# Kernel tuning notes

Hardware: AMD Instinct MI355X
Metric: run time of the kernel (lower is better)

## Reference

```python
import jax
import jax.numpy as jnp
from jax import lax

D_MODEL = 2048
BATCH = 2
SEQ = 16384
DEPTH = 2

N_A_LAYERS = DEPTH // 2
N_B_LAYERS = DEPTH - N_A_LAYERS
RMS_EPS = 1e-6

RET_HEADS = 8
RET_QK_DIM = D_MODEL // RET_HEADS
RET_V_DIM = 2 * RET_QK_DIM
RET_CHUNK = 128
ROPE_BASE = 10000.0
RET_PROJ = 2 * RET_HEADS * RET_QK_DIM + 2 * RET_HEADS * RET_V_DIM

NSA_Q_HEADS = 16
NSA_KV_HEADS = 4
NSA_GROUP = NSA_Q_HEADS // NSA_KV_HEADS
NSA_HEAD_DIM = 128
N_BRANCH = 3
CMP_BLOCK = 32
CMP_STRIDE = 16
CMP_HIDDEN = 256
SLC_BLOCK = 64
SLC_TOPK = 16
WIN = 512
NSA_Q_BLOCK = 64
CMP_RATIO = CMP_BLOCK // CMP_STRIDE
SLC_RATIO = SLC_BLOCK // CMP_STRIDE
NSA_Q_PROJ = NSA_Q_HEADS * NSA_HEAD_DIM + N_BRANCH * NSA_Q_HEADS
NSA_KV_PROJ = 2 * N_BRANCH * NSA_KV_HEADS * NSA_HEAD_DIM
NEG = -1e30
SEL_FORCE = 1e30

D_FF = 4096
CONV_W = 3


def rmsnorm(x, gain):
    xf = x.astype(jnp.float32)
    y = xf * lax.rsqrt(jnp.mean(xf * xf, axis=-1, keepdims=True) + RMS_EPS)
    return (y * gain.astype(jnp.float32)).astype(x.dtype)


def rotary(x, pos):
    half = x.shape[-1] // 2
    freqs = ROPE_BASE ** (-jnp.arange(half, dtype=jnp.float32) / half)
    ang = pos[:, None] * freqs[None, :]
    cos = jnp.cos(ang)[None, :, None, :]
    sin = jnp.sin(ang)[None, :, None, :]
    x1 = x[..., :half].astype(jnp.float32)
    x2 = x[..., half:].astype(jnp.float32)
    return jnp.concatenate([x1 * cos - x2 * sin, x1 * sin + x2 * cos], axis=-1).astype(x.dtype)


def retention(xn, w_in, gn_gain, w_out):
    B, S, _ = xn.shape
    H, dk, dv, C = RET_HEADS, RET_QK_DIM, RET_V_DIM, RET_CHUNK
    nC = S // C
    proj = xn @ w_in
    q, k, v, g = jnp.split(proj, [H * dk, 2 * H * dk, 2 * H * dk + H * dv], axis=-1)
    pos = jnp.arange(S, dtype=jnp.float32)
    q = rotary(q.reshape(B, S, H, dk), pos)
    k = rotary(k.reshape(B, S, H, dk), pos) * (dk ** -0.5)
    v = v.reshape(B, S, H, dv)

    def chunks(t):
        return t.reshape(B, nC, C, H, t.shape[-1]).transpose(0, 3, 1, 2, 4)

    qc, kc, vc = chunks(q), chunks(k), chunks(v)
    log_gamma = jnp.log(1.0 - 2.0 ** (-5.0 - jnp.arange(H, dtype=jnp.float32)))
    idx = jnp.arange(C, dtype=jnp.float32)
    diff = idx[:, None] - idx[None, :]
    decay_in = jnp.where(diff >= 0, jnp.exp(jnp.maximum(diff, 0.0)[None] * log_gamma[:, None, None]), 0.0)
    scores = jnp.einsum('bhnqd,bhnkd->bhnqk', qc, kc) * decay_in[None, :, None]
    inner = jnp.einsum('bhnqk,bhnke->bhnqe', scores, vc)

    q_decay = jnp.exp((idx[None, :] + 1.0) * log_gamma[:, None])
    k_decay = jnp.exp((C - 1.0 - idx[None, :]) * log_gamma[:, None])
    chunk_decay = jnp.exp(C * log_gamma)

    def step(state, inp):
        q_i, k_i, v_i = inp
        cross = jnp.einsum('bhqd,bhde->bhqe', q_i, state) * q_decay[None, :, :, None]
        state = state * chunk_decay[None, :, None, None] + jnp.einsum(
            'bhkd,bhke->bhde', k_i * k_decay[None, :, :, None], v_i)
        return state, cross

    state0 = jnp.zeros((B, H, dk, dv), jnp.float32)
    xs = (qc.transpose(2, 0, 1, 3, 4), kc.transpose(2, 0, 1, 3, 4), vc.transpose(2, 0, 1, 3, 4))
    _, cross = lax.scan(step, state0, xs)
    out = inner + cross.transpose(1, 2, 0, 3, 4)
    out = out.transpose(0, 2, 3, 1, 4).reshape(B, S, H, dv).astype(jnp.float32)
    mu = jnp.mean(out, axis=-1, keepdims=True)
    var = jnp.mean(jnp.square(out - mu), axis=-1, keepdims=True)
    out = ((out - mu) * lax.rsqrt(var + RMS_EPS)).reshape(B, S, H * dv) * gn_gain.astype(jnp.float32)
    y = jax.nn.silu(g.astype(jnp.float32)) * out
    return y.astype(xn.dtype) @ w_out


def conv_ffn(xn, w_in, conv_w, conv_b, w_out):
    S = xn.shape[1]
    u = xn @ w_in
    up = jnp.pad(u, ((0, 0), (CONV_W - 1, 0), (0, 0)))
    c = conv_b
    for tap in range(CONV_W):
        c = c + up[:, tap:tap + S] * conv_w[tap]
    a, b = jnp.split(c, 2, axis=-1)
    return (jax.nn.silu(a) * b) @ w_out


def compress_blocks(t, pe, w1, w2):
    B, S, H, d = t.shape
    n = S // CMP_STRIDE
    n_cmp = n - CMP_RATIO + 1
    ch = t.reshape(B, n, CMP_STRIDE, H, d)
    blocks = jnp.concatenate([ch[:, r:r + n_cmp] for r in range(CMP_RATIO)], axis=2)
    blocks = blocks + pe[None, None, :, None, :]
    blocks = blocks.transpose(0, 1, 3, 2, 4).reshape(B, n_cmp, H, CMP_BLOCK * d)
    return jax.nn.gelu(blocks @ w1) @ w2


def nsa_shared_kv(hn, w_kv, cmp_pe_k, cmp_w1_k, cmp_w2_k, cmp_pe_v, cmp_w1_v, cmp_w2_v):
    B, S, _ = hn.shape
    kv = (hn @ w_kv).reshape(B, S, 2 * N_BRANCH, NSA_KV_HEADS, NSA_HEAD_DIM)
    k_cmp = compress_blocks(kv[:, :, 0], cmp_pe_k, cmp_w1_k, cmp_w2_k)
    v_cmp = compress_blocks(kv[:, :, 1], cmp_pe_v, cmp_w1_v, cmp_w2_v)
    return (k_cmp, v_cmp, kv[:, :, 2], kv[:, :, 3], kv[:, :, 4], kv[:, :, 5])


def nsa_attention(xn, w_q, w_o, k_cmp, v_cmp, k_slc, v_slc, k_win, v_win):
    B, S, _ = xn.shape
    Hkv, G, d, Qb = NSA_KV_HEADS, NSA_GROUP, NSA_HEAD_DIM, NSA_Q_BLOCK
    proj = xn @ w_q
    q = proj[..., :NSA_Q_HEADS * d].reshape(B, S, Hkv, G, d) * (d ** -0.5)
    gates = jax.nn.sigmoid(proj[..., NSA_Q_HEADS * d:].astype(jnp.float32)).reshape(B, S, Hkv, G, N_BRANCH)
    n_cmp = k_cmp.shape[1]
    n_sel = S // SLC_BLOCK
    top_k = min(SLC_TOPK, n_sel)
    cmp_end = jnp.arange(n_cmp) * CMP_STRIDE + CMP_BLOCK - 1
    ks_blk = k_slc.reshape(B, n_sel, SLC_BLOCK, Hkv, d).transpose(0, 3, 1, 2, 4)
    vs_blk = v_slc.reshape(B, n_sel, SLC_BLOCK, Hkv, d).transpose(0, 3, 1, 2, 4)
    kw_pad = jnp.pad(k_win, ((0, 0), (WIN, 0), (0, 0), (0, 0)))
    vw_pad = jnp.pad(v_win, ((0, 0), (WIN, 0), (0, 0), (0, 0)))
    bi = jnp.arange(B)[:, None, None, None]
    hi = jnp.arange(Hkv)[None, None, :, None]
    j_sel = jnp.arange(n_sel)

    def block(start):
        qb = lax.dynamic_slice_in_dim(q, start, Qb, axis=1)
        gb = lax.dynamic_slice_in_dim(gates, start, Qb, axis=1)
        t = start + jnp.arange(Qb)
        s = jnp.einsum('bqhgd,bchd->bhgqc', qb, k_cmp).astype(jnp.float32)
        m_cmp = cmp_end[None, :] <= t[:, None]
        p_cmp = jax.nn.softmax(jnp.where(m_cmp, s, NEG), axis=-1) * m_cmp
        o_cmp = jnp.einsum('bhgqc,bchd->bqhgd', p_cmp.astype(v_cmp.dtype), v_cmp)
        imp = p_cmp.sum(axis=2)
        imp = jnp.pad(imp, ((0, 0), (0, 0), (0, 0), (CMP_RATIO - 1, CMP_RATIO - 1)))
        p_slc = imp[..., 0:SLC_RATIO * n_sel:SLC_RATIO]
        for r in range(1, SLC_RATIO + CMP_RATIO - 1):
            p_slc = p_slc + imp[..., r:r + SLC_RATIO * n_sel:SLC_RATIO]
        cur = t // SLC_BLOCK
        forced = (j_sel[None, :] == 0) | (j_sel[None, :] == cur[:, None]) | (j_sel[None, :] == cur[:, None] - 1)
        valid = j_sel[None, :] <= cur[:, None]
        sel_score = jnp.where(forced, SEL_FORCE, jnp.where(valid, p_slc, NEG))
        _, idx = lax.top_k(sel_score.transpose(0, 2, 1, 3), top_k)
        kg = ks_blk[bi, hi, idx].reshape(B, Qb, Hkv, top_k * SLC_BLOCK, d)
        vg = vs_blk[bi, hi, idx].reshape(B, Qb, Hkv, top_k * SLC_BLOCK, d)
        tok = (idx[..., None] * SLC_BLOCK + jnp.arange(SLC_BLOCK)).reshape(B, Qb, Hkv, top_k * SLC_BLOCK)
        m_slc = (tok <= t[None, :, None, None])[:, :, :, None, :]
        s = jnp.einsum('bqhgd,bqhkd->bqhgk', qb, kg).astype(jnp.float32)
        p = jax.nn.softmax(jnp.where(m_slc, s, NEG), axis=-1)
        o_slc = jnp.einsum('bqhgk,bqhkd->bqhgd', p.astype(vg.dtype), vg)
        kw = lax.dynamic_slice_in_dim(kw_pad, start, WIN + Qb, axis=1)
        vw = lax.dynamic_slice_in_dim(vw_pad, start, WIN + Qb, axis=1)
        pos = start - WIN + jnp.arange(WIN + Qb)
        m_win = (pos[None, :] <= t[:, None]) & (pos[None, :] > t[:, None] - WIN) & (pos[None, :] >= 0)
        s = jnp.einsum('bqhgd,bkhd->bhgqk', qb, kw).astype(jnp.float32)
        p = jax.nn.softmax(jnp.where(m_win, s, NEG), axis=-1)
        o_win = jnp.einsum('bhgqk,bkhd->bqhgd', p.astype(vw.dtype), vw)
        o = gb[..., 0:1] * o_cmp + gb[..., 1:2] * o_slc + gb[..., 2:3] * o_win
        return o.astype(xn.dtype)

    starts = jnp.arange(S // Qb) * Qb
    out = lax.map(block, starts)
    out = out.transpose(1, 0, 2, 3, 4, 5).reshape(B, S, NSA_Q_HEADS * d)
    return out @ w_o


def setup_inputs(seed: int = 0) -> dict:
    key = jax.random.key(seed)
    ks = jax.random.split(key, 24)
    f32 = jnp.float32
    d = NSA_HEAD_DIM

    def nrm(k, shape, scale):
        return jax.random.normal(k, shape, f32) * scale

    return {
        "x": nrm(ks[0], (BATCH, SEQ, D_MODEL), 1.0),
        "norm_mix_gain": 1.0 + nrm(ks[1], (DEPTH, D_MODEL), 0.02),
        "norm_ffn_gain": 1.0 + nrm(ks[2], (DEPTH, D_MODEL), 0.02),
# ... rest of the reference not shown
```

## Files before the change

### kernel.hip

```cpp
#include <hip/hip_runtime.h>
#include <hip/hip_cooperative_groups.h>
#include <cstdio>
namespace cg = cooperative_groups;

#ifndef MULTI
#define MULTI 0
#endif

#define LAS __attribute__((address_space(3)))
typedef unsigned short bf16_t;
typedef short bf16x8 __attribute__((ext_vector_type(8)));
typedef float f32x4 __attribute__((ext_vector_type(4)));
typedef unsigned u32x2 __attribute__((ext_vector_type(2)));
typedef unsigned u32x4 __attribute__((ext_vector_type(4)));

constexpr int S_ = 16384, D_ = 2048;
constexpr size_t MiB = 1048576;
constexpr size_t OFF_W_RIN = 0, OFF_W_ROUT = 48 * MiB, OFF_W_KV = 64 * MiB, OFF_W_C1K = 76 * MiB, OFF_W_C1V = 78 * MiB,
                 OFF_W_C2K = 80 * MiB, OFF_W_C2V = 80 * MiB + 131072, OFF_W_Q = 81 * MiB, OFF_W_O = 90 * MiB,
                 OFF_W_FIN = 98 * MiB  , OFF_W_FOUT = 162 * MiB  , OFF_ROPE = 194 * MiB, OFF_PEB = 210 * MiB, OFF_BAR = 210 * MiB + 65536, OFF_SS = 210 * MiB + 131072  ,
                 OFF_XN = 211 * MiB, OFF_ACT = 275 * MiB;
constexpr size_t OFF_Q = OFF_ACT, OFF_K = OFF_ACT + 64 * MiB, OFF_KTD = OFF_ACT + 128 * MiB, OFF_VT = OFF_ACT + 192 * MiB,
                 OFF_ST = OFF_ACT + 320 * MiB, OFF_SD = OFF_ACT + 448 * MiB, OFF_Y = OFF_ACT + 512 * MiB, WS_NEED = OFF_ACT + 640 * MiB;
constexpr size_t OFF_U = OFF_ACT, OFF_AB = OFF_ACT + 256 * MiB;
// ... 289 lines not shown
    const char* Q; const char* ST; long dA, dB; bf16_t* Y; int nt;
    __device__ __forceinline__ long nunits() const { return 8 * 64 * 2; }
    __device__ __forceinline__ unsigned rowA(int R) const { return (unsigned)R * 4096u; }
    static constexpr unsigned ldb = 32768u;
    __device__ __forceinline__ void unit(long L, UInfo& u) const { const int pn = (int)L & 1, c = ((int)L >> 1) & 63, h = (int)L >> 7;
        u.a = Q + ((size_t)(c * 256) * 2048 + h * 256) * 2; u.b = ST + ((size_t)(h * 512 + pn * 256) * S_ + c * 256) * 2; u.r0 = c * 256; u.c0 = h * 512 + pn * 256; u.x0 = h; u.x1 = 0; }
    __device__ __forceinline__ size_t aK(int kt) const { return kt < 4 ? (size_t)kt * 128 : (size_t)(dA + (long)(kt - 4) * 128); }
    __device__ __forceinline__ size_t bK(int kt) const { return kt < 4 ? (size_t)kt * 128 : (size_t)(dB + (long)(kt - 4) * 128); }
    __device__ __forceinline__ void epi(const AccT& acc, const UInfo& u, int wr, int wc, int fr, int fq) const {
        const float l2g = log2gamma(u.x0);
#pragma unroll
        EPI_ROWS { const int i = EPI_ROW; const float qd = fexp2((float)(i + 1) * l2g); bf16_t* rp = Y + (size_t)(u.r0 + i) * 4096 + u.c0;
#pragma unroll
            for (int bj = 0; bj < 2; ++bj) { const f32x4 v = acc[ai][bj][m][0] * qd, v2 = acc[ai][bj][m][1] * qd; *(u32x4*)(rp + 128 * bj + 32 * wc + 8 * fq) = (u32x4){pk_bf16(v[0], v[1]), pk_bf16(v[2], v[3]), pk_bf16(v2[0], v2[1]), pk_bf16(v2[2], v2[3])}; } }
    }
};

__device__ __forceinline__ void transpose_job(const float* __restrict__ src, bf16_t* __restrict__ dst, int K, int N, int Npad, int kvperm, LAS float* tile, const float* gain = nullptr) {
    const int tk = K / 64, tn = Npad / 256, ntile = tk * tn; const int tid = ltid();
    for (int t = blockIdx.x; t < ntile; t += gridDim.x) {
        const int k0 = (t % tk) * 64, n0 = (t / tk) * 256;
        { const int r0 = tid >> 6, cc = tid & 63; float v[8][4];
#pragma unroll
          for (int i = 0; i < 8; ++i)
#pragma unroll
              for (int q = 0; q < 4; ++q) { const int n = n0 + cc + 64 * q; v[i][q] = (n < N) ? src[(size_t)(k0 + r0 + 8 * i) * N + n] : 0.f; }
#pragma unroll
          for (int i = 0; i < 8; ++i) { const float gk = gain ? gain[k0 + r0 + 8 * i] : 1.0f;
#pragma unroll
              for (int q = 0; q < 4; ++q) tile[(r0 + 8 * i) * 257 + cc + 64 * q] = v[i][q] * gk; } }
        __syncthreads();
        { const int rr = tid >> 1, c0 = (tid & 1) * 32;
          int n = n0 + rr; if (kvperm) { const int j = n >> 9; const int jp = (j == 3) ? 4 : ((j == 4) ? 3 : j); n = jp * 512 + (n & 511); }
          bf16_t* dp = dst + (size_t)n * K + k0 + c0;
#pragma unroll
          for (int g = 0; g < 4; ++g) { float x[8];
#pragma unroll
              for (int j = 0; j < 8; ++j) x[j] = tile[(c0 + 8 * g + j) * 257 + rr];
              *(u32x4*)(dp + 8 * g) = (u32x4){pk_bf16(x[0], x[1]), pk_bf16(x[2], x[3]), pk_bf16(x[4], x[5]), pk_bf16(x[6], x[7])}; } }
        __syncthreads();
    }
}
__device__ __forceinline__ void prep_phase(CP p, LAS unsigned char* lds) {
    LAS float* tile = (LAS float*)lds; unsigned char* ws = p->ws;
    transpose_job(p->ret_w_in, (bf16_t*)(ws + OFF_W_RIN), 2048, 12288, 12288, 0, tile);
    transpose_job(p->ret_w_out, (bf16_t*)(ws + OFF_W_ROUT), 4096, 2048, 2048, 0, tile);
    transpose_job(p->w_kv, (bf16_t*)(ws + OFF_W_KV), 2048, 3072, 3072, 1, tile, p->kv_gain);
    transpose_job(p->w1_k, (bf16_t*)(ws + OFF_W_C1K), 4096, 256, 256, 0, tile);
    transpose_job(p->w1_v, (bf16_t*)(ws + OFF_W_C1V), 4096, 256, 256, 0, tile);
    transpose_job(p->w2_k, (bf16_t*)(ws + OFF_W_C2K), 256, 128, 256, 0, tile);
    transpose_job(p->w2_v, (bf16_t*)(ws + OFF_W_C2V), 256, 128, 256, 0, tile);
    transpose_job(p->w_q, (bf16_t*)(ws + OFF_W_Q), 2048, 2096, 2304, 0, tile, p->norm_mix + 2048);
    transpose_job(p->w_o, (bf16_t*)(ws + OFF_W_O), 2048, 2048, 2048, 0, tile);
    transpose_job(p->ffn_w_in, (bf16_t*)(ws + OFF_W_FIN), 2048, 8192, 8192, 0, tile, p->norm_ffn);
    transpose_job(p->ffn_w_in + (size_t)2048 * 8192, (bf16_t*)(ws + OFF_W_FIN + 32 * MiB), 2048, 8192, 8192, 0, tile, p->norm_ffn + 2048);
    transpose_job(p->ffn_w_out, (bf16_t*)(ws + OFF_W_FOUT), 4096, 2048, 2048, 0, tile);
    transpose_job(p->ffn_w_out + (size_t)4096 * 2048, (bf16_t*)(ws + OFF_W_FOUT + 16 * MiB), 4096, 2048, 2048, 0, tile);
    { float* ss = (float*)(ws + OFF_SS); for (int i = blockIdx.x * 512 + ltid(); i < 8 * S_; i += gridDim.x * 512) ss[i] = 0.f; }
    { float2* rope = (float2*)(ws + OFF_ROPE); const int gsz = gridDim.x * 512;
      for (int i = blockIdx.x * 512 + ltid(); i < S_ * 128; i += gsz) { const int t = i >> 7, dd = i & 127;
          const float freq = exp2f(-(float)dd * (13.287712379549449f / 128.0f)); const double rev = (double)t * (double)freq * 0.15915494309189535;
          const float fx = (float)(rev - rint(rev)); rope[i] = make_float2(__builtin_amdgcn_cosf(fx), __builtin_amdgcn_sinf(fx)); } }
    if (blockIdx.x < 128) { const int kv = blockIdx.x >> 6, oc = blockIdx.x & 63; const float* pe = kv ? p->pe_v : p->pe_k; const float* w1 = kv ? p->w1_v : p->w1_k; float* peb = (float*)(ws + OFF_PEB) + kv * 256;
        const int tid = ltid(), g = tid >> 7, r = tid & 127, n = 4 * oc + g; float s = 0.f;
#pragma unroll 8
        for (int j = 0; j < 32; ++j) { const int k = r + 128 * j; s += pe[k] * w1[(size_t)k * 256 + n]; }
        s = wave_sum(s, tid & 63);
        __syncthreads(); if ((tid & 63) == 0) tile[tid >> 6] = s; __syncthreads();
        if (tid < 4) peb[4 * oc + tid] = tile[2 * tid] + tile[2 * tid + 1];
        __syncthreads(); }
}
__device__ __forceinline__ void rmsnorm_phase(const float* h, const float* g1, bf16_t* o1, const float* g2, bf16_t* o2) {
    const int w = ltid() >> 6, lane = ltid() & 63;
    for (int row = blockIdx.x * 8 + w; row < S_; row += gridDim.x * 8) {
        const f32x4* p = (const f32x4*)(h + (size_t)row * 2048); f32x4 v[8]; float ss = 0.f;
#pragma unroll
        for (int i = 0; i < 8; ++i) { v[i] = p[lane + 64 * i]; ss += v[i][0] * v[i][0] + v[i][1] * v[i][1] + v[i][2] * v[i][2] + v[i][3] * v[i][3]; }
        ss = wave_sum(ss, lane); const float r = rsqrtf(ss * (1.0f / 2048.0f) + 1e-6f);
#pragma unroll
        for (int i = 0; i < 8; ++i) { const int col = (lane + 64 * i) * 4; const f32x4 g = *(const f32x4*)(g1 + col);
            *(u32x2*)(o1 + (size_t)row * 2048 + col) = (u32x2){pk_bf16(v[i][0] * r * g[0], v[i][1] * r * g[1]), pk_bf16(v[i][2] * r * g[2], v[i][3] * r * g[3])};
            if (o2) { const f32x4 gg = *(const f32x4*)(g2 + col);
                *(u32x2*)(o2 + (size_t)row * 2048 + col) = (u32x2){pk_bf16(v[i][0] * r * gg[0], v[i][1] * r * gg[1]), pk_bf16(v[i][2] * r * gg[2], v[i][3] * r * gg[3])}; } }
    }
}
__device__ __forceinline__ void finalnorm_phase(float* h, const float* g1) {
    const int w = ltid() >> 6, lane = ltid() & 63;
    for (int row = blockIdx.x * 8 + w; row < S_; row += gridDim.x * 8) {
        f32x4* p = (f32x4*)(h + (size_t)row * 2048); f32x4 v[8]; float ss = 0.f;
#pragma unroll
        for (int i = 0; i < 8; ++i) { v[i] = p[lane + 64 * i]; ss += v[i][0] * v[i][0] + v[i][1] * v[i][1] + v[i][2] * v[i][2] + v[i][3] * v[i][3]; }
        ss = wave_sum(ss, lane); const float r = rsqrtf(ss * (1.0f / 2048.0f) + 1e-6f);
#pragma unroll
        for (int i = 0; i < 8; ++i) { const f32x4 g = *(const f32x4*)(g1 + (lane + 64 * i) * 4); p[lane + 64 * i] = v[i] * r * g; }
    }
}
__device__ __forceinline__ void scan_phase(bf16_t* ST) {
    for (int it = blockIdx.x * 512 + ltid(); it < 4096 * 32; it += gridDim.x * 512) {
        const int r = it >> 5, d8 = it & 31; const float cd = fexp2(256.0f * log2gamma(r >> 9));
        bf16_t* p = ST + (size_t)r * S_ + d8 * 8; float s[8];
#pragma unroll
        for (int j = 0; j < 8; ++j) s[j] = 0.f;
        for (int c = 0; c < 64; ++c) { const u32x4 v = *(const u32x4*)(p + c * 256);
            *(u32x4*)(p + c * 256) = (u32x4){pk_bf16(s[0], s[1]), pk_bf16(s[2], s[3]), pk_bf16(s[4], s[5]), pk_bf16(s[6], s[7])};
#pragma unroll
            for (int j = 0; j < 4; ++j) { s[2 * j] = s[2 * j] * cd + bflo(v[j]); s[2 * j + 1] = s[2 * j + 1] * cd + bfhi(v[j]); } }
    }
}
__device__ __forceinline__ void gn_phase(bf16_t* Y, const float* gain) {
    const int w = ltid() >> 6, lane = ltid() & 63;
    for (int g = blockIdx.x * 8 + w; g < S_ * 8; g += gridDim.x * 8) {
        bf16_t* p = Y + (size_t)g * 512 + lane * 8; const u32x4 v = *(const u32x4*)p; float x[8];
#pragma unroll
        for (int j = 0; j < 4; ++j) { x[2 * j] = bflo(v[j]); x[2 * j + 1] = bfhi(v[j]); }
        float s = 0.f;
#pragma unroll
        for (int j = 0; j < 8; ++j) s += x[j];
        const float mu = wave_sum(s, lane) * (1.0f / 512.0f); float q = 0.f;
#pragma unroll
        for (int j = 0; j < 8; ++j) { x[j] -= mu; q += x[j] * x[j]; }
        const float r = rsqrtf(wave_sum(q, lane) * (1.0f / 512.0f) + 1e-6f); const float* gp = gain + (g & 7) * 512 + lane * 8;
        const f32x4 g0 = *(const f32x4*)gp, g1 = *(const f32x4*)(gp + 4);
        *(u32x4*)p = (u32x4){pk_bf16(x[0] * r * g0[0], x[1] * r * g0[1]), pk_bf16(x[2] * r * g0[2], x[3] * r * g0[3]), pk_bf16(x[4] * r * g1[0], x[5] * r * g1[1]), pk_bf16(x[6] * r * g1[2], x[7] * r * g1[3])};
    }
}
__device__ __forceinline__ void conv_phase(const bf16_t* U, bf16_t* AB, const float* cw, const float* cb) {
    for (int it = blockIdx.x * 512 + ltid(); it < 512 * 512; it += gridDim.x * 512) {
        const int n8 = (it & 511) * 8, t0 = (it >> 9) * 32;
        float wa[3][8], wb[3][8], ba[8], bb[8];
#pragma unroll
        for (int tp = 0; tp < 3; ++tp)
#pragma unroll
            for (int j = 0; j < 8; ++j) { wa[tp][j] = cw[tp * 8192 + n8 + j]; wb[tp][j] = cw[tp * 8192 + 4096 + n8 + j]; }
#pragma unroll
        for (int j = 0; j < 8; ++j) { ba[j] = cb[n8 + j]; bb[j] = cb[4096 + n8 + j]; }
        float pa[2][8], pb[2][8];
#pragma unroll
        for (int k = 0; k < 2; ++k) { const int t = t0 - 2 + k; u32x4 va = (u32x4){0, 0, 0, 0}, vb = (u32x4){0, 0, 0, 0};
            if (t >= 0) { va = *(const u32x4*)(U + (size_t)t * 8192 + n8); vb = *(const u32x4*)(U + (size_t)t * 8192 + 4096 + n8); }
#pragma unroll
            for (int j = 0; j < 4; ++j) { pa[k][2 * j] = bflo(va[j]); pa[k][2 * j + 1] = bfhi(va[j]); pb[k][2 * j] = bflo(vb[j]); pb[k][2 * j + 1] = bfhi(vb[j]); } }
#pragma unroll 8
        for (int k = 0; k < 32; ++k) { const int t = t0 + k; const u32x4 va = *(const u32x4*)(U + (size_t)t * 8192 + n8), vb = *(const u32x4*)(U + (size_t)t * 8192 + 4096 + n8);
            float xa[8], xb[8], o[8];
#pragma unroll
            for (int j = 0; j < 4; ++j) { xa[2 * j] = bflo(va[j]); xa[2 * j + 1] = bfhi(va[j]); xb[2 * j] = bflo(vb[j]); xb[2 * j + 1] = bfhi(vb[j]); }
#pragma unroll
            for (int j = 0; j < 8; ++j) { const float a = ba[j] + wa[0][j] * pa[0][j] + wa[1][j] * pa[1][j] + wa[2][j] * xa[j]; const float b = bb[j] + wb[0][j] * pb[0][j] + wb[1][j] * pb[1][j] + wb[2][j] * xb[j];
                o[j] = a * sigmoidf_(a) * b; pa[0][j] = pa[1][j]; pa[1][j] = xa[j]; pb[0][j] = pb[1][j]; pb[1][j] = xb[j]; }
            *(u32x4*)(AB + (size_t)t * 4096 + n8) = (u32x4){pk_bf16(o[0], o[1]), pk_bf16(o[2], o[3]), pk_bf16(o[4], o[5]), pk_bf16(o[6], o[7])}; }
    }
}

constexpr int A_KT = 0, A_VT = 17408, A_BUFSZ = 34816, A_PSL = 69632, A_SEL = 69632 + 65536, LDS_ST = 139264;
constexpr float LOG2E = 1.4426950408889634f;
struct AttnState { f32x4 ot[8][2]; float m[2], l[2]; };

template <int MODE>
__device__ __forceinline__ void attn_compute(LAS unsigned char* lds, int boff, int tile, const bf16x8 (&qf)[2][4], AttnState& st, const int (&tpos)[2], int qb, int w, int lane,
                                             const float (&mfin)[2], const float (&linv)[2], bool rs0, bool rs1, bool masked, bool a0, bool a1) {
    const int l16 = lane & 15, g4 = lane >> 4;
    f32x4 s[4][2];
#pragma unroll
    for (int mt = 0; mt < 4; ++mt) { s[mt][0] = (f32x4){0.f, 0.f, 0.f, 0.f}; s[mt][1] = (f32x4){0.f, 0.f, 0.f, 0.f}; }
#pragma unroll
    for (int ks = 0; ks < 4; ++ks) {
        bf16x8 kf[4];
#pragma unroll
        for (int mt = 0; mt < 4; ++mt) kf[mt] = *(const LAS bf16x8*)(lds + boff + A_KT + (16 * mt + l16) * 272 + ks * 64 + g4 * 16);
        if (a0) {
#pragma unroll
            for (int mt = 0; mt < 4; ++mt) s[mt][0] = __builtin_amdgcn_mfma_f32_16x16x32_bf16(kf[mt], qf[0][ks], s[mt][0], 0, 0, 0);
        }
        if (a1) {
#pragma unroll
            for (int mt = 0; mt < 4; ++mt) s[mt][1] = __builtin_amdgcn_mfma_f32_16x16x32_bf16(kf[mt], qf[1][ks], s[mt][1], 0, 0, 0);
        }
        if (ks & 1) __builtin_amdgcn_sched_barrier(0);
    }
    if (masked) {
#pragma unroll
        for (int nt = 0; nt < 2; ++nt) { const int t = tpos[nt]; const int tl = w * 8 + nt * 4 + (l16 >> 2);
#pragma unroll
            for (int mt = 0; mt < 4; ++mt)
#pragma unroll
                for (int j = 0; j < 4; ++j) { const int kl = 16 * mt + 4 * g4 + j; const int key = tile * 64 + kl; bool v;
                    if (MODE == 0 || MODE == 1) v = key <= ((t - 31) >> 4);
                    else if (MODE == 2) v = (kl <= tl);
                    else v = (key <= t) && (key > t - 512);
                    s[mt][nt][j] = v ? s[mt][nt][j] : -__builtin_inff(); } }
    }
    bf16x8 pf[2][2];
#pragma unroll
    for (int nt = 0; nt < 2; ++nt) {
        if (nt ? a1 : a0) {
            const bool rowsel = nt ? rs1 : rs0;
            const float bias = (MODE == 2 && !rowsel) ? -__builtin_inff() : 0.f;
            float mx = -1e30f;
#pragma unroll
            for (int mt = 0; mt < 4; ++mt)
#pragma unroll
                for (int j = 0; j < 4; ++j) {
                    const float sv = s[mt][nt][j] * LOG2E + bias;
                    s[mt][nt][j] = sv; mx = fmaxf(mx, sv); }
            float mnew, alpha = 1.f;
            if (MODE == 1) mnew = mfin[nt];
            else { mx = fmaxf(mx, shx(mx, 16, lane)); mx = fmaxf(mx, shx(mx, 32, lane)); mnew = fmaxf(st.m[nt], mx); alpha = fexp2(st.m[nt] - mnew); st.m[nt] = mnew; }
            float ps = 0.f;
#pragma unroll
            for (int mt = 0; mt < 4; ++mt)
#pragma unroll
                for (int j = 0; j < 4; ++j) { float pv = fexp2(s[mt][nt][j] - mnew); if (MODE == 1) pv *= linv[nt]; s[mt][nt][j] = pv; ps += pv; }
            if (MODE != 1) st.l[nt] = st.l[nt] * alpha + ps;
            if (MODE == 2 || MODE == 3) {
#pragma unroll
                for (int md = 0; md < 8; ++md) st.ot[md][nt] = st.ot[md][nt] * alpha;
            }
            if (MODE == 1) {
#pragma unroll
                for (int mt = 0; mt < 4; ++mt) { float a = s[mt][nt][0] + s[mt][nt][1] + s[mt][nt][2] + s[mt][nt][3], lst = s[mt][nt][3];
                    a += shx(a, 1, lane); a += shx(a, 2, lane); lst += shx(lst, 1, lane); lst += shx(lst, 2, lane);
                    if ((l16 & 3) == 0) { const int jb = tile * 16 + 4 * mt + g4; LAS float* pp = (LAS float*)(lds + A_PSL) + (w * 8 + nt * 4 + (l16 >> 2)) * 256;
                        atomicAdd((float*)(pp + jb), a); if (jb + 1 < 256) atomicAdd((float*)(pp + jb + 1), lst); } }
            }
            if (MODE != 0) {
#pragma unroll
                for (int kk = 0; kk < 2; ++kk) { const u32x4 pk = (u32x4){pk_bf16(s[2 * kk][nt][0], s[2 * kk][nt][1]), pk_bf16(s[2 * kk][nt][2], s[2 * kk][nt][3]), pk_bf16(s[2 * kk + 1][nt][0], s[2 * kk + 1][nt][1]), pk_bf16(s[2 * kk + 1][nt][2], s[2 * kk + 1][nt][3])};
                    pf[nt][kk] = __builtin_bit_cast(bf16x8, pk); }
            }
        } else { pf[nt][0] = (bf16x8){0, 0, 0, 0, 0, 0, 0, 0}; pf[nt][1] = (bf16x8){0, 0, 0, 0, 0, 0, 0, 0}; }
    }
    if (MODE != 0) {
#pragma unroll
        for (int kk = 0; kk < 2; ++kk)
#pragma unroll
            for (int mg = 0; mg < 2; ++mg) {
                bf16x8 vf[4];
#pragma unroll
                for (int q = 0; q < 4; ++q) { const LAS unsigned char* vb = lds + boff + A_VT + (16 * (4 * mg + q) + l16) * 136 + kk * 64 + g4 * 8;
                    const u32x2 v0 = *(const LAS u32x2*)vb, v1 = *(const LAS u32x2*)(vb + 32); vf[q] = __builtin_bit_cast(bf16x8, ((u32x4){v0[0], v0[1], v1[0], v1[1]})); }
                if (a0) {
#pragma unroll
                    for (int q = 0; q < 4; ++q) st.ot[4 * mg + q][0] = __builtin_amdgcn_mfma_f32_16x16x32_bf16(vf[q], pf[0][kk], st.ot[4 * mg + q][0], 0, 0, 0);
                }
                if (a1) {
#pragma unroll
                    for (int q = 0; q < 4; ++q) st.ot[4 * mg + q][1] = __builtin_amdgcn_mfma_f32_16x16x32_bf16(vf[q], pf[1][kk], st.ot[4 * mg + q][1], 0, 0, 0);
                }
                if (mg == 1) __builtin_amdgcn_sched_barrier(0);
            }
    }
}
template <int MODE>
__device__ __forceinline__ void attn_tiles(LAS unsigned char* lds, const bf16_t* kp, size_t kstride, const bf16_t* vp, size_t vstride, int tile_lo, int tile_hi,
                                           const bf16x8 (&qf)[2][4], AttnState& st, const int (&tpos)[2], int qb, int w, int lane, const float (&mfin)[2], const float (&linv)[2]) {
    if (tile_lo >= tile_hi) return;
    int tid = w * 64 + lane; asm volatile("" : "+v"(tid)); const int l16 = lane & 15;
    const int krow = tid >> 3, kc = (tid & 7) * 16, vrow = tid >> 2, vc = (tid & 3) * 16;
    u32x4 kr0, kr1, vr0 = (u32x4){0, 0, 0, 0}, vr1 = (u32x4){0, 0, 0, 0};
#define A_LOAD(T) do { const bf16_t* kg = kp + (size_t)((T) * 64 + krow) * kstride + kc; kr0 = *(const u32x4*)kg; kr1 = *(const u32x4*)(kg + 8); \
        if (MODE != 0) { const bf16_t* vg = vp + (size_t)vrow * vstride + (T) * 64 + vc; vr0 = *(const u32x4*)vg; vr1 = *(const u32x4*)(vg + 8); } } while (0)
#define A_WRITE(BO) do { LAS unsigned char* kd = lds + (BO) + A_KT + krow * 272 + kc * 2; *(LAS u32x4*)kd = kr0; *(LAS u32x4*)(kd + 16) = kr1; \
        if (MODE != 0) { LAS unsigned char* vd = lds + (BO) + A_VT + vrow * 136 + vc * 2; *(LAS u32x2*)vd = (u32x2){vr0[0], vr0[1]}; *(LAS u32x2*)(vd + 8) = (u32x2){vr0[2], vr0[3]}; *(LAS u32x2*)(vd + 16) = (u32x2){vr1[0], vr1[1]}; *(LAS u32x2*)(vd + 24) = (u32x2){vr1[2], vr1[3]}; } } while (0)
    A_LOAD(tile_lo);
    __syncthreads();
    A_WRITE(0);
    if (tile_lo + 1 < tile_hi) A_LOAD(tile_lo + 1);
    __syncthreads();
    unsigned selw0 = 0u, selw1 = 0u;
    for (int tile = tile_lo; tile < tile_hi; ++tile) {
        const int boff = ((tile - tile_lo) & 1) * A_BUFSZ;
        if (MODE == 2 && (tile == tile_lo || (tile & 31) == 0)) { const int tw = tile >> 5;
            selw0 = *(const LAS unsigned*)(lds + A_SEL + ((w * 8 + (l16 >> 2)) * 8 + tw) * 4); selw1 = *(const LAS unsigned*)(lds + A_SEL + ((w * 8 + 4 + (l16 >> 2)) * 8 + tw) * 4); }
        if (tile + 1 < tile_hi) { A_WRITE(boff ^ A_BUFSZ); if (tile + 2 < tile_hi) A_LOAD(tile + 2); }
        bool rs0 = true, rs1 = true, active = true;
        if (MODE == 2) { const unsigned bit = 1u << (tile & 31);
            rs0 = (selw0 & bit) != 0u; rs1 = (selw1 & bit) != 0u; active = __ballot(rs0 || rs1) != 0ull; }
        if (active) {
            bool masked;
            if (MODE == 0 || MODE == 1) masked = (tile * 64 + 63 > 4 * qb - 2);
            else if (MODE == 2) masked = (tile == qb);
            else masked = (tile == qb) || (tile <= qb - 8);
            const bool a0 = (MODE != 2) || (__ballot(rs0) != 0ull), a1 = (MODE != 2) || (__ballot(rs1) != 0ull);
            attn_compute<MODE>(lds, boff, tile, qf, st, tpos, qb, w, lane, mfin, linv, rs0, rs1, masked, a0, a1);
        }
        __syncthreads();
    }
#undef A_LOAD
#undef A_WRITE
}
template <int BR>
__device__ __forceinline__ void attn_finish(AttnState& st, const float* gates, float* oacc, bf16_t* att, const int (&tpos)[2], int hkv, int lane) {
    const int l16 = lane & 15, g4 = lane >> 4, g = l16 & 3;
#pragma unroll
    for (int nt = 0; nt < 2; ++nt) {
        const int t = tpos[nt]; float sc = gates[(size_t)t * 48 + (hkv * 4 + g) * 3 + BR];
        if (BR != 0) { float l = st.l[nt]; l += shx(l, 16, lane); l += shx(l, 32, lane); sc = (l > 0.f) ? sc / l : 0.f; }
        const size_t base = (size_t)t * 2048 + (hkv * 4 + g) * 128 + 4 * g4;
#pragma unroll
        for (int md = 0; md < 8; ++md) { f32x4 v = st.ot[md][nt] * sc; float* op = oacc + base + 16 * md;
            if (BR == 0) *(f32x4*)op = v;
            else if (BR == 1) *(f32x4*)op = *(const f32x4*)op + v;
            else { v = v + *(const f32x4*)op; *(u32x2*)(att + base + 16 * md) = (u32x2){pk_bf16(v[0], v[1]), pk_bf16(v[2], v[3])}; } }
    }
}
__device__ __forceinline__ void attn_reset(AttnState& st) {
#pragma unroll
    for (int md = 0; md < 8; ++md) { st.ot[md][0] = (f32x4){0.f, 0.f, 0.f, 0.f}; st.ot[md][1] = (f32x4){0.f, 0.f, 0.f, 0.f}; }
    st.m[0] = st.m[1] = -1e30f; st.l[0] = st.l[1] = 0.f;
}
__device__ __forceinline__ void attn_item(unsigned char* ws, LAS unsigned char* lds, int hkv, int qb) {
    int tid = ltid(); asm volatile("" : "+v"(tid)); const int w = tid >> 6, lane = tid & 63, l16 = lane & 15, g4 = lane >> 4;
    const bf16_t* QB = (const bf16_t*)(ws + OFF_QB); const bf16_t* KVTOK = (const bf16_t*)(ws + OFF_KVTOK); const bf16_t* KVT = (const bf16_t*)(ws + OFF_KVT);
    const bf16_t* KC = (const bf16_t*)(ws + OFF_KCMP); const bf16_t* VC = (const bf16_t*)(ws + OFF_VCMPT);
    const float* gates = (const float*)(ws + OFF_GATES); float* oacc = (float*)(ws + OFF_OACC); bf16_t* att = (bf16_t*)(ws + OFF_ATT);
    int tpos[2]; bf16x8 qf[2][4];
#pragma unroll
    for (int nt = 0; nt < 2; ++nt) { tpos[nt] = qb * 64 + w * 8 + nt * 4 + (l16 >> 2); const bf16_t* qp = QB + (size_t)tpos[nt] * 2048 + (hkv * 4 + (l16 & 3)) * 128 + g4 * 8;
#pragma unroll
        for (int ks = 0; ks < 4; ++ks) qf[nt][ks] = *(const bf16x8*)(qp + ks * 32); }
    __syncthreads();
    { LAS float* pp = (LAS float*)(lds + A_PSL) + w * 2048;
#pragma unroll
      for (int i = 0; i < 32; ++i) pp[lane + 64 * i] = 0.f; }
    AttnState st; float mfin[2] = {0.f, 0.f}, linv[2] = {0.f, 0.f};
    const int ncmp_tiles = (4 * qb + 3 + 63) >> 6;
    attn_reset(st);
    attn_tiles<0>(lds, KC + (size_t)hkv * 1024 * 128, 128, VC, 1024, 0, ncmp_tiles, qf, st, tpos, qb, w, lane, mfin, linv);
#pragma unroll
    for (int nt = 0; nt < 2; ++nt) { float l = st.l[nt]; l += shx(l, 16, lane); l += shx(l, 32, lane); mfin[nt] = st.m[nt]; linv[nt] = (l > 0.f) ? 1.0f / l : 0.f; }
    attn_reset(st);
    attn_tiles<1>(lds, KC + (size_t)hkv * 1024 * 128, 128, VC + (size_t)hkv * 128 * 1024, 1024, 0, ncmp_tiles, qf, st, tpos, qb, w, lane, mfin, linv);
    attn_finish<0>(st, gates, oacc, att, tpos, hkv, lane);
    __syncthreads();
    {
        LAS unsigned* sel = (LAS unsigned*)(lds + A_SEL) + w * 64;
        if (qb < 16) {
            if (lane < 8) { for (int tk = 0; tk < 8; ++tk) { const int lo = lane * 32; unsigned wd = 0; if (qb >= lo + 31) wd = 0xffffffffu; else if (qb >= lo) wd = (2u << (qb - lo)) - 1u; sel[tk * 8 + lane] = wd; } }
        } else {
            for (int tk = 0; tk < 8; ++tk) {
                const LAS float* pp = (const LAS float*)(lds + A_PSL) + (w * 8 + tk) * 256;
                unsigned key[4]; bool forced[4];
#pragma unroll
                for (int i = 0; i < 4; ++i) { const int j = lane + 64 * i; const float sc = pp[j]; const bool elig = (j >= 1) && (j <= qb - 2);
                    forced[i] = (j == 0) || (j == qb) || (j == qb - 1); key[i] = elig ? (__float_as_uint(sc) + 1u) : 0u; }
                unsigned prefix = 0u;
                for (int bit = 30; bit >= 0; --bit) { const unsigned cand = prefix | (1u << bit); int cnt = 0;
#pragma unroll
                    for (int i = 0; i < 4; ++i) cnt += __popcll(__ballot(key[i] >= cand));
                    if (cnt >= 13) prefix = cand; }
                int cgt = 0;
#pragma unroll
                for (int i = 0; i < 4; ++i) cgt += __popcll(__ballot(key[i] > prefix));
                const int need = 13 - cgt; int base = 0;
#pragma unroll
                for (int i = 0; i < 4; ++i) { const unsigned long long eqm = __ballot(key[i] == prefix);
                    const int rank = base + (int)__builtin_amdgcn_mbcnt_hi((unsigned)(eqm >> 32), __builtin_amdgcn_mbcnt_lo((unsigned)eqm, 0u));
                    const bool taken = forced[i] || (key[i] > prefix) || (key[i] == prefix && rank < need);
                    const unsigned long long bal = __ballot(taken); if (lane == 0) { sel[tk * 8 + 2 * i] = (unsigned)bal; sel[tk * 8 + 2 * i + 1] = (unsigned)(bal >> 32); }
                    base += __popcll(eqm); }
            }
        }
    }
    __syncthreads();
    attn_reset(st);
    attn_tiles<2>(lds, KVTOK + 2 * 512 + hkv * 128, 2048, KVT + (size_t)(hkv * 128) * S_, S_, 0, qb + 1, qf, st, tpos, qb, w, lane, mfin, linv);
    attn_finish<1>(st, gates, oacc, att, tpos, hkv, lane);
    attn_reset(st);
    attn_tiles<3>(lds, KVTOK + 3 * 512 + hkv * 128, 2048, KVT + (size_t)(512 + hkv * 128) * S_, S_, (qb - 8) > 0 ? (qb - 8) : 0, qb + 1, qf, st, tpos, qb, w, lane, mfin, linv);
    attn_finish<2>(st, gates, oacc, att, tpos, hkv, lane);
}
__device__ __forceinline__ void attn_phase(unsigned char* ws, LAS unsigned char* lds) {
#pragma nounroll
    for (int it = blockIdx.x; it < 1024; it += gridDim.x) {
        const int c = it & 255, r = it >> 8;
        attn_item(ws, lds, r, (r & 1) ? 255 - c : c);
    }
}


#define XB_TMO      128
#define XB_XCNT(j)  (256  + 64 * (j))
#define XB_XSUB(j)  (1280 + 64 * (j))
#define XB_XGEN(j)  (2304 + 64 * (j))
#define XB_TOP      3328
#define XB_TOPGEN   3392
#define XCD_BAR_WORDS 3456
#define XB_SPIN_CAP (1u << 22)
__device__ __forceinline__ unsigned xb_ld(unsigned* p)              { return __hip_atomic_load(p, __ATOMIC_RELAXED, __HIP_MEMORY_SCOPE_AGENT); }
__device__ __forceinline__ unsigned xb_add(unsigned* p, unsigned v) { return __hip_atomic_fetch_add(p, v, __ATOMIC_RELAXED, __HIP_MEMORY_SCOPE_AGENT); }
__device__ __forceinline__ unsigned xb_xcc_id() { return (unsigned)__builtin_amdgcn_s_getreg((3 << 11) | 20) & 0xFu; }
#define XB_SPIN(cond, bar) do { unsigned _sp = 0; while (cond) { __builtin_amdgcn_s_sleep(1); \
    if ((++_sp & 255u) == 0u) { if (xb_ld(&(bar)[XB_TMO])) break; if (_sp > XB_SPIN_CAP) { atomicAdd(&(bar)[XB_TMO], 1u); break; } } } } while (0)
struct XcdBarrier { unsigned* bar; unsigned x; volatile LAS unsigned* st; };
__device__ __forceinline__ XcdBarrier xcd_barrier_post(unsigned* bar, volatile LAS unsigned* st) {
    XcdBarrier b; b.bar = bar; b.x = xb_xcc_id(); b.st = st;
    if (threadIdx.x == 0) (void)xb_add(&bar[XB_XCNT(b.x)], 1u);
    return b;
}
__device__ __forceinline__ void xcd_barrier_complete(unsigned* bar, unsigned x, unsigned& nloc, unsigned& nx) {
    const unsigned G = gridDim.x * gridDim.y * gridDim.z;
    unsigned sum, cnt, mine, sp = 0u;
    for (;;) {
        sum = 0u; cnt = 0u; mine = 0u;
#pragma unroll
        for (unsigned j = 0; j < 16; ++j) { const unsigned c = xb_ld(&bar[XB_XCNT(j)]); sum += c; cnt += (c > 0u) ? 1u : 0u; mine = (j == x) ? c : mine; }
        if (sum == G) break;
        __builtin_amdgcn_s_sleep(1);
        if ((++sp & 255u) == 0u) { if (xb_ld(&bar[XB_TMO])) break; if (sp > XB_SPIN_CAP) { atomicAdd(&bar[XB_TMO], 1u); break; } }
    }
    nloc = mine > 0u ? mine : 1u; nx = cnt > 0u ? cnt : 1u;
}
__device__ __forceinline__ void xcd_barrier(const XcdBarrier& b) {
    asm volatile("s_waitcnt vmcnt(0)" ::: "memory");
    __syncthreads();
    if (threadIdx.x == 0) {
        unsigned* bar = b.bar;
        __builtin_amdgcn_s_waitcnt(0);
        unsigned nloc = b.st[0], nx = b.st[1];
        if (nloc == 0u) { xcd_barrier_complete(bar, b.x, nloc, nx); b.st[0] = nloc; b.st[1] = nx; }
        const unsigned old = xb_add(&bar[XB_XSUB(b.x)], 1u);
        const unsigned gen = old / nloc;
        if (old + 1u == (gen + 1u) * nloc) {
            __builtin_amdgcn_fence(__ATOMIC_RELEASE, "agent");
            asm volatile("s_waitcnt vmcnt(0)" ::: "memory");
            const unsigned og = xb_add(&bar[XB_TOP], 1u);
            const unsigned tg = og / nx;
            if (og + 1u == (tg + 1u) * nx) xb_add(&bar[XB_TOPGEN], 1u);
            else XB_SPIN(xb_ld(&bar[XB_TOPGEN]) == tg, bar);
            __builtin_amdgcn_fence(__ATOMIC_ACQUIRE, "agent");
            xb_add(&bar[XB_XGEN(b.x)], 1u);
            asm volatile("s_waitcnt vmcnt(0)" ::: "memory");
        } else {
            XB_SPIN(xb_ld(&bar[XB_XGEN(b.x)]) == gen, bar);
            __builtin_amdgcn_fence(__ATOMIC_ACQUIRE, "agent");
            asm volatile("s_waitcnt vmcnt(0)" ::: "memory");
        }
    }
    __syncthreads();
}

constexpr int NPH = 23;
__device__ __forceinline__ void run_phase(CP p, int ph, int b, LAS unsigned char* lds) {
    asm volatile("" : "+s"(p));
    unsigned char* ws = p->ws;
    const float* xb = p->x + (size_t)b * S_ * D_; float* hb = p->out + (size_t)b * S_ * D_;
    bf16_t* XN = (bf16_t*)(ws + OFF_XN);
    const int layer = (ph >= 13) ? 1 : 0;
    switch (ph) {
    case 0: prep_phase(p, lds); break;
    case 1: rmsnorm_phase(xb, p->norm_mix, XN, nullptr, nullptr); break;
    case 2: {
        Prob2D<EpiQK> g1{(const char*)XN, (const char*)(ws + OFF_W_RIN), 4096u, 4096u, 32, 64, 16, EpiQK{(bf16_t*)(ws + OFF_Q), (bf16_t*)(ws + OFF_K), (bf16_t*)(ws + OFF_KTD), (const float2*)(ws + OFF_ROPE)}};
        gemm_phase(lds, g1);
        Prob2D<EpiStore> g2{(const char*)(ws + OFF_W_RIN) + (size_t)4096 * 4096, (const char*)XN, 4096u, 4096u, 32, 16, 64, EpiStore{(bf16_t*)(ws + OFF_VT), (size_t)S_}};
        gemm_phase(lds, g2);
    } break;
    case 3: {
        ProbKV g3{(const char*)(ws + OFF_VT), (const char*)(ws + OFF_KTD), (bf16_t*)(ws + OFF_ST), 4};
        gemm_phase(lds, g3);
        ProbS g4{(const char*)(ws + OFF_Q), (const char*)(ws + OFF_K), (bf16_t*)(ws + OFF_SD), 4};
        gemm_phase(lds, g4);
    } break;
    case 4: scan_phase((bf16_t*)(ws + OFF_ST)); break;
    case 5: {
        ProbOut g5{(const char*)(ws + OFF_Q), (const char*)(ws + OFF_ST), (long)OFF_SD - (long)OFF_Q, (long)OFF_VT - (long)OFF_ST, (bf16_t*)(ws + OFF_Y), 8};
        gemm_phase(lds, g5);
    } break;
    case 6: gn_phase((bf16_t*)(ws + OFF_Y), p->ret_gn); break;
    case 7: {
        Prob2D<EpiGate> g6{(const char*)XN, (const char*)(ws + OFF_W_RIN) + (size_t)8192 * 4096, 4096u, 4096u, 32, 64, 16, EpiGate{(bf16_t*)(ws + OFF_Y)}};
        gemm_phase(lds, g6);
    } break;
    case 8: {
        Prob2D<EpiRes> g7{(const char*)(ws + OFF_Y), (const char*)(ws + OFF_W_ROUT), 8192u, 8192u, 64, 64, 8, EpiRes{xb, hb, XN, (float*)(ws + OFF_SS) + (size_t)(b * 4 + 0) * S_}};
        gemm_phase(lds, g7);
    } break;
    case 10: case 20: {
        Prob2D<EpiStoreRS> g8{(const char*)XN, (const char*)(ws + OFF_W_FIN + (size_t)layer * 32 * MiB), 4096u, 4096u, 32, 64, 32, EpiStoreRS{(bf16_t*)(ws + OFF_U), (size_t)8192, (const float*)(ws + OFF_SS) + (size_t)(b * 4 + (layer ? 2 : 0)) * S_}};
        gemm_phase(lds, g8);
    } break;
    case 11: case 21: conv_phase((const bf16_t*)(ws + OFF_U), (bf16_t*)(ws + OFF_AB), p->ffn_conv_w + (size_t)layer * 3 * 8192, p->ffn_conv_b + (size_t)layer * 8192); break;
    case 12: case 22: {
        Prob2D<EpiRes> g9{(const char*)(ws + OFF_AB), (const char*)(ws + OFF_W_FOUT + (size_t)layer * 16 * MiB), 8192u, 8192u, 64, 64, 8, EpiRes{hb, hb, layer ? (bf16_t*)nullptr : XN, layer ? (float*)nullptr : (float*)(ws + OFF_SS) + (size_t)(b * 4 + 1) * S_}};
        gemm_phase(lds, g9);
    } break;
    case 14: {
        const float* ss1 = (const float*)(ws + OFF_SS) + (size_t)(b * 4 + 1) * S_;
        Prob2D<EpiStoreRS> g10{(const char*)XN, (const char*)(ws + OFF_W_KV), 4096u, 4096u, 32, 64, 8, EpiStoreRS{(bf16_t*)(ws + OFF_KVTOK), (size_t)2048, ss1}};
        gemm_phase(lds, g10);
        Prob2D<EpiStoreCS> g11{(const char*)(ws + OFF_W_KV) + (size_t)2048 * 4096, (const char*)XN, 4096u, 4096u, 32, 4, 64, EpiStoreCS{(bf16_t*)(ws + OFF_KVT), (size_t)S_, ss1}};
        gemm_phase(lds, g11);
    } break;
    case 15: {
        ProbCmp1 a{(const char*)(ws + OFF_KVTOK), (const char*)(ws + OFF_W_C1K), 8192u, 64, 16, EpiGelu{(bf16_t*)(ws + OFF_H1), (const float*)(ws + OFF_PEB)}};
        gemm_phase(lds, a, (int)gridDim.x - 32);
        ProbCmp1 v{(const char*)(ws + OFF_KVTOK) + 1024, (const char*)(ws + OFF_W_C1V), 8192u, 64, 16, EpiGelu{(bf16_t*)(ws + OFF_H1) + 4096 * 256, (const float*)(ws + OFF_PEB) + 256}};
        gemm_phase(lds, v, (int)gridDim.x - 16);
        Prob2D<EpiQproj> g12{(const char*)XN, (const char*)(ws + OFF_W_Q), 4096u, 4096u, 32, 64, 9, EpiQproj{(bf16_t*)(ws + OFF_QB), (float*)(ws + OFF_GATES), (const float*)(ws + OFF_SS) + (size_t)(b * 4 + 1) * S_}};
        gemm_phase(lds, g12);
    } break;
    case 16: {
        Prob2D<EpiKcmp> a{(const char*)(ws + OFF_H1), (const char*)(ws + OFF_W_C2K), 512u, 512u, 4, 16, 1, EpiKcmp{(bf16_t*)(ws + OFF_KCMP)}};
        gemm_phase(lds, a);
        Prob2D<EpiVcmp> v{(const char*)(ws + OFF_W_C2V), (const char*)(ws + OFF_H1) + (size_t)4096 * 256 * 2, 512u, 512u, 4, 1, 16, EpiVcmp{(bf16_t*)(ws + OFF_VCMPT)}};
        gemm_phase(lds, v);
    } break;
    case 17: attn_phase(ws, lds); break;
    case 18: {
        Prob2D<EpiRes> g{(const char*)(ws + OFF_ATT), (const char*)(ws + OFF_W_O), 4096u, 4096u, 32, 64, 8, EpiRes{hb, hb, XN, (float*)(ws + OFF_SS) + (size_t)(b * 4 + 2) * S_}};
        gemm_phase(lds, g);
    } break;
    case 23: finalnorm_phase(hb, p->final_gain); break;
    default: break;
    }
}

#if MULTI
__global__ void __launch_bounds__(512) phase_kernel(Params p, int ph, int b) {
// ... 56 lines not shown
```

Baseline: 11.01 ms.

## Stage selected-branch KV tiles in pairs to halve barriers per tile

Adds a dedicated loop for the selected-attention branch that loads and writes two 64-token K/V tiles per stage into double-buffered LDS (four tile buffers) and computes both before one barrier. The selection bitmask is moved after the four buffers, replacing the previous PSL region layout. The aim is to halve the number of block-wide synchronisations and deepen prefetch across the sparse tile loop. In exchange it uses more LDS and registers, which may reduce occupancy, and it loads tiles that the selection mask may then skip.

```diff
diff --git a/kernel.hip b/kernel.hip
--- a/kernel.hip
+++ b/kernel.hip
@@ -465,7 +465,7 @@
     }
 }
 
-constexpr int A_KT = 0, A_VT = 17408, A_BUFSZ = 34816, A_PSL = 69632, A_SEL = 69632 + 65536, LDS_ST = 139264;
+constexpr int A_KT = 0, A_VT = 17408, A_BUFSZ = 34816, A_PSL = 69632, A_SEL = 4 * A_BUFSZ, LDS_ST = A_SEL + 2048;
 constexpr float LOG2E = 1.4426950408889634f;
 struct AttnState { f32x4 ot[8][2]; float m[2], l[2]; };
 
@@ -602,6 +602,47 @@
 #undef A_LOAD
 #undef A_WRITE
 }
+__device__ __forceinline__ void attn_tiles_slc2(LAS unsigned char* lds, const bf16_t* kp, size_t kstride, const bf16_t* vp, size_t vstride, int n,
+                                                const bf16x8 (&qf)[2][4], AttnState& st, const int (&tpos)[2], int qb, int w, int lane, const float (&mfin)[2], const float (&linv)[2]) {
+    int tid = w * 64 + lane; asm volatile("" : "+v"(tid)); const int l16 = lane & 15;
+    const int krow = tid >> 3, kc = (tid & 7) * 16, vrow = tid >> 2, vc = (tid & 3) * 16;
+    const int nst = (n + 1) >> 1; constexpr int STG = 2 * A_BUFSZ;
+    u32x4 kX0, kX1, vX0, vX1, kY0 = (u32x4){0, 0, 0, 0}, kY1 = (u32x4){0, 0, 0, 0}, vY0 = (u32x4){0, 0, 0, 0}, vY1 = (u32x4){0, 0, 0, 0};
+#define S_LOAD1(T, S) do { const bf16_t* kg = kp + (size_t)((T) * 64 + krow) * kstride + kc; k##S##0 = *(const u32x4*)kg; k##S##1 = *(const u32x4*)(kg + 8); \
+        const bf16_t* vg = vp + (size_t)vrow * vstride + (T) * 64 + vc; v##S##0 = *(const u32x4*)vg; v##S##1 = *(const u32x4*)(vg + 8); } while (0)
+#define S_WRITE1(BO, S) do { LAS unsigned char* kd = lds + (BO) + A_KT + krow * 272 + kc * 2; *(LAS u32x4*)kd = k##S##0; *(LAS u32x4*)(kd + 16) = k##S##1; \
+        LAS unsigned char* vd = lds + (BO) + A_VT + vrow * 136 + vc * 2; *(LAS u32x2*)vd = (u32x2){v##S##0[0], v##S##0[1]}; *(LAS u32x2*)(vd + 8) = (u32x2){v##S##0[2], v##S##0[3]}; *(LAS u32x2*)(vd + 16) = (u32x2){v##S##1[0], v##S##1[1]}; *(LAS u32x2*)(vd + 24) = (u32x2){v##S##1[2], v##S##1[3]}; } while (0)
+#define S_LOADS(SG) do { S_LOAD1(2 * (SG), X); if (2 * (SG) + 1 < n) S_LOAD1(2 * (SG) + 1, Y); } while (0)
+#define S_WRITES(SG, BASE) do { S_WRITE1((BASE), X); if (2 * (SG) + 1 < n) S_WRITE1((BASE) + A_BUFSZ, Y); } while (0)
+    S_LOADS(0);
+    __syncthreads();
+    S_WRITES(0, 0);
+    if (nst > 1) S_LOADS(1);
+    __syncthreads();
+    unsigned selw0 = 0u, selw1 = 0u;
+    for (int s = 0; s < nst; ++s) {
+        const int base = (s & 1) * STG;
+        if ((s & 15) == 0) { const int tw = s >> 4;
+            selw0 = *(const LAS unsigned*)(lds + A_SEL + ((w * 8 + (l16 >> 2)) * 8 + tw) * 4); selw1 = *(const LAS unsigned*)(lds + A_SEL + ((w * 8 + 4 + (l16 >> 2)) * 8 + tw) * 4); }
+        if (s + 1 < nst) { S_WRITES(s + 1, base ^ STG); if (s + 2 < nst) S_LOADS(s + 2); }
+#pragma unroll
+        for (int hf = 0; hf < 2; ++hf) {
+            const int tile = 2 * s + hf;
+            if (tile < n) {
+                const unsigned bit = 1u << (tile & 31);
+                const bool rs0 = (selw0 & bit) != 0u, rs1 = (selw1 & bit) != 0u;
+                const bool a0 = __ballot(rs0) != 0ull, a1 = __ballot(rs1) != 0ull;
+                if (a0 || a1) attn_compute<2>(lds, base + hf * A_BUFSZ, tile, qf, st, tpos, qb, w, lane, mfin, linv, rs0, rs1, tile == qb, a0, a1);
+            }
+        }
+        asm volatile("s_waitcnt lgkmcnt(0)" ::: "memory"); __builtin_amdgcn_s_barrier(); asm volatile("" ::: "memory");
+    }
+    __syncthreads();
+#undef S_LOAD1
+#undef S_WRITE1
+#undef S_LOADS
+#undef S_WRITES
+}
 template <int BR>
 __device__ __forceinline__ void attn_finish(AttnState& st, const float* gates, float* oacc, bf16_t* att, const int (&tpos)[2], int hkv, int lane) {
     const int l16 = lane & 15, g4 = lane >> 4, g = l16 & 3;
@@ -677,7 +718,7 @@
     }
     __syncthreads();
     attn_reset(st);
-    attn_tiles<2>(lds, KVTOK + 2 * 512 + hkv * 128, 2048, KVT + (size_t)(hkv * 128) * S_, S_, 0, qb + 1, qf, st, tpos, qb, w, lane, mfin, linv);
+    attn_tiles_slc2(lds, KVTOK + 2 * 512 + hkv * 128, 2048, KVT + (size_t)(hkv * 128) * S_, S_, qb + 1, qf, st, tpos, qb, w, lane, mfin, linv);
     attn_finish<1>(st, gates, oacc, att, tpos, hkv, lane);
     attn_reset(st);
     attn_tiles<3>(lds, KVTOK + 3 * 512 + hkv * 128, 2048, KVT + (size_t)(512 + hkv * 128) * S_, S_, (qb - 8) > 0 ? (qb - 8) : 0, qb + 1, qf, st, tpos, qb, w, lane, mfin, linv);
```

New measurement: 10.86 ms. No clear change (-1.3%).
